# Kernel optimization log

Hardware: AMD Instinct MI355X
Metric: run time of the kernel (lower is better)

Reference implementation:

```python
"""Hybrid bidirectional encoder trunk: DEPTH layers of [half-step SwiGLU FFN] -> [parallel gated merge of three token mixers: bidirectional HGRN2 recurrence, gated short conv, 2-D neighbourhood attention] -> [half-step SwiGLU FFN], then a final RMSNorm.
The same parameters are applied to two request groups:
  x_prompt (BATCH, SEQ, D_MODEL)         -> y_prompt (BATCH, SEQ, D_MODEL)
  x_sample (DEC_BATCH, DEC_SEQ, D_MODEL) -> y_sample (DEC_BATCH, DEC_SEQ, D_MODEL)
Tokens form a grid with row = t // GRID_W, column = t % GRID_W.
"""
import jax, jax.numpy as jnp
from jax import lax
import numpy as np

D_MODEL = 1024
BATCH = 16
SEQ = 2048
DEPTH = 4
DEC_BATCH = 8
DEC_SEQ = 4096

GRID_W = 64
RMS_EPS = 1e-6
F_FLOOR = 1e-30
MASK_VALUE = -1e30
D_FF = 2816
HG_HEADS = 4
HG_DK = 128
HG_DV = 128
HG_KWIDTH = HG_HEADS * HG_DK
HG_WIDTH = HG_HEADS * HG_DV
HG_CHUNK = 64
CV_GROUPS = 4
CV_GROUP_DIM = 128
CV_WIDTH = CV_GROUPS * CV_GROUP_DIM
CONV_K = 3
NA_HEADS = 8
NA_DH = 64
NA_WIDTH = NA_HEADS * NA_DH
NA_KH = 8
NA_KW = 16
NA_QB = 16
NA_NQB = GRID_W // NA_QB
NA_KBW = NA_QB + NA_KW
NA_SCALE = NA_DH ** -0.5
IN_WIDTHS = (HG_KWIDTH, HG_WIDTH, HG_KWIDTH, HG_KWIDTH, HG_WIDTH,
             CV_WIDTH, CV_WIDTH, CV_WIDTH,
             NA_WIDTH, NA_WIDTH, NA_WIDTH,
             D_MODEL, D_MODEL, D_MODEL)
N_IN = sum(IN_WIDTHS)


def rmsnorm(x, gain):
    x32 = x.astype(jnp.float32)
    y = x32 * lax.rsqrt(jnp.mean(x32 * x32, axis=-1, keepdims=True) + RMS_EPS)
    return (y * gain.astype(jnp.float32)).astype(x.dtype)


def swiglu_ffn(x, norm_g, w_gu, w_down):
    h = rmsnorm(x, norm_g) @ w_gu
    a, b = jnp.split(h, 2, axis=-1)
    return (jax.nn.silu(a) * b) @ w_down


def hgrn2_lower_bounds(lb_logits):
    p = jax.nn.softmax(lb_logits.astype(jnp.float32), axis=1)
    return jnp.cumsum(p, axis=1) - p[:, :1]


def hgrn2_gates(z, lb):
    z32 = z.astype(jnp.float32)
    f = lb + (1.0 - lb) * jax.nn.sigmoid(z32)
    logf = jnp.log(jnp.maximum(f, F_FLOOR))
    k = (1.0 - lb) * jax.nn.sigmoid(-z32)
    return k, logf


def hgrn2_chunk_scan(q, k, v, logf):
    B, T, H, DK = q.shape
    DV = v.shape[-1]
    C = HG_CHUNK
    N = T // C

    def to_chunks(a):
        return a.reshape(B, N, C, H, a.shape[-1]).transpose(1, 0, 3, 2, 4)

    tri = jnp.asarray(np.tril(np.ones((C, C), dtype=bool)))[:, :, None]

    def step(S, inp):
        qc, kc, vc, lc = inp
        b = jnp.cumsum(lc, axis=2)
        o_inter = jnp.einsum('bhtk,bhkv->bhtv', qc * jnp.exp(b), S)
        diff = b[:, :, :, None, :] - b[:, :, None, :, :]
        decay = jnp.where(tri, jnp.exp(jnp.where(tri, diff, 0.0)), 0.0)
        A = jnp.einsum('bhtk,bhtsk->bhts', qc, decay * kc[:, :, None, :, :])
        o_intra = jnp.einsum('bhts,bhsv->bhtv', A, vc)
        b_end = b[:, :, -1, :]
        S = jnp.exp(b_end)[..., None] * S + jnp.einsum(
            'bhsk,bhsv->bhkv', kc * jnp.exp(b_end[:, :, None, :] - b), vc)
        return S, o_inter + o_intra

    S0 = jnp.zeros((B, H, DK, DV), jnp.float32)
    _, o = lax.scan(step, S0, (to_chunks(q), to_chunks(k), to_chunks(v), to_chunks(logf)))
    return o.transpose(1, 0, 3, 2, 4).reshape(B, T, H, DV)


def neighbourhood_attention(q, k, v, rpb):
    B, T, H, dh = q.shape
    rows = T // GRID_W
    kh = min(NA_KH, rows)
    qg = q.reshape(B, rows, NA_NQB, NA_QB, H, dh).transpose(1, 0, 2, 3, 4, 5)
    kg = k.reshape(B, rows, GRID_W, H, dh)
    vg = v.reshape(B, rows, GRID_W, H, dh)
    qcol = np.arange(GRID_W).reshape(NA_NQB, NA_QB)
    kstart = np.clip(np.arange(NA_NQB) * NA_QB - NA_KW // 2, 0, GRID_W - NA_KBW)
    kcol = kstart[:, None] + np.arange(NA_KBW)
    cs = np.clip(qcol - NA_KW // 2, 0, GRID_W - NA_KW)
    col_ok = jnp.asarray((kcol[:, None, :] >= cs[..., None]) & (kcol[:, None, :] < cs[..., None] + NA_KW))
    dc = np.clip(kcol[:, None, :] - qcol[..., None] + NA_KW - 1, 0, 2 * NA_KW - 2)
    rpb_col = rpb.astype(jnp.float32)[:, :, dc]

    def one_row(args):
        r, q_row = args
        rs = jnp.clip(r - kh // 2, 0, rows - kh)
        k_win = lax.dynamic_slice_in_dim(kg, rs, kh, axis=1)[:, :, kcol]
        v_win = lax.dynamic_slice_in_dim(vg, rs, kh, axis=1)[:, :, kcol]
        s = jnp.einsum('bjqhd,bajkhd->bhjqak', q_row, k_win).astype(jnp.float32) * NA_SCALE
        dr = rs + jnp.arange(kh) - r + NA_KH - 1
        bias = jnp.take(rpb_col, dr, axis=1).transpose(0, 2, 3, 1, 4)
        s = jnp.where(col_ok[:, :, None, :], s + bias, MASK_VALUE)
        p = jax.nn.softmax(s, axis=(-2, -1))
        o = jnp.einsum('bhjqak,bajkhd->bjqhd', p.astype(v_win.dtype), v_win)
        return o.reshape(B, GRID_W, H * dh)

    out = lax.map(one_row, (jnp.arange(rows), qg))
    return out.transpose(1, 0, 2, 3).reshape(B, T, H * dh)


def hybrid_mixer(u, layer_lb, w_in, hg_out_norm, w_hg_out, conv_w, conv_b, w_cv_out,
                 na_rpb, w_na_out, w_out):
    B, T, _ = u.shape
    proj = u @ w_in
    splits = np.cumsum(IN_WIDTHS)[:-1].tolist()
    (hq, hi, hzf, hzb, hg, ca, cb, cc, nq, nk, nv, g_hg, g_cv, g_na) = jnp.split(proj, splits, axis=-1)

    q = hq.reshape(B, T, HG_HEADS, HG_DK).astype(jnp.float32)
    v = hi.reshape(B, T, HG_HEADS, HG_DV).astype(jnp.float32)
    k_f, logf_f = hgrn2_gates(hzf.reshape(B, T, HG_HEADS, HG_DK), layer_lb[0].reshape(HG_HEADS, HG_DK))
    k_b, logf_b = hgrn2_gates(hzb.reshape(B, T, HG_HEADS, HG_DK), layer_lb[1].reshape(HG_HEADS, HG_DK))
    flip = lambda a: jnp.flip(a, axis=1)
    o = hgrn2_chunk_scan(q, k_f, v, logf_f) + flip(hgrn2_chunk_scan(flip(q), flip(k_b), flip(v), flip(logf_b)))
    o = o * lax.rsqrt(jnp.mean(o * o, axis=-1, keepdims=True) + RMS_EPS) \
        * hg_out_norm.astype(jnp.float32).reshape(HG_HEADS, HG_DV)
    o = o.reshape(B, T, HG_WIDTH) * jax.nn.silu(hg.astype(jnp.float32))
    y_hg = o.astype(u.dtype) @ w_hg_out

    z = cc * ca
    zc = lax.conv_general_dilated(z, conv_w[:, None, :].astype(z.dtype), window_strides=(1,),
                                  padding=((CONV_K // 2, CONV_K // 2),),
                                  dimension_numbers=('NWC', 'WIO', 'NWC'),
                                  feature_group_count=CV_WIDTH)
    y_cv = (cb * (zc + conv_b)) @ w_cv_out

    o_na = neighbourhood_attention(nq.reshape(B, T, NA_HEADS, NA_DH), nk.reshape(B, T, NA_HEADS, NA_DH),
                                   nv.reshape(B, T, NA_HEADS, NA_DH), na_rpb)
    y_na = o_na @ w_na_out

    m = jax.nn.sigmoid(g_hg) * y_hg + jax.nn.sigmoid(g_cv) * y_cv + jax.nn.sigmoid(g_na) * y_na
    return m @ w_out


def run_trunk(x, ffn1_norm, ffn1_w_gu, ffn1_w_down, mix_norm, w_in, hg_lb_logits, hg_out_norm,
              w_hg_out, conv_w, conv_b, w_cv_out, na_rpb, w_na_out, w_out,
              ffn2_norm, ffn2_w_gu, ffn2_w_down, final_norm):
    lb_all = hgrn2_lower_bounds(hg_lb_logits)
    for l in range(DEPTH):
        x = x + 0.5 * swiglu_ffn(x, ffn1_norm[l], ffn1_w_gu[l], ffn1_w_down[l])
        x = x + hybrid_mixer(rmsnorm(x, mix_norm[l]), lb_all[:, l], w_in[l], hg_out_norm[l], w_hg_out[l],
                             conv_w[l], conv_b[l], w_cv_out[l], na_rpb[l], w_na_out[l], w_out[l])
        x = x + 0.5 * swiglu_ffn(x, ffn2_norm[l], ffn2_w_gu[l], ffn2_w_down[l])
    return rmsnorm(x, final_norm)


def setup_inputs(seed: int = 0) -> dict:
    key = jax.random.key(seed)
    ks = jax.random.split(key, 24)
    nrm = lambda k, shape, scale: jax.random.normal(k, shape, jnp.float32) * scale
    L, D = DEPTH, D_MODEL
    return {
        'x_prompt': nrm(ks[0], (BATCH, SEQ, D), 1.0),
        'x_sample': nrm(ks[1], (DEC_BATCH, DEC_SEQ, D), 1.0),
        'ffn1_norm': 1.0 + nrm(ks[2], (L, D), 0.02),
        'ffn1_w_gu': nrm(ks[3], (L, D, 2 * D_FF), D ** -0.5),
        'ffn1_w_down': nrm(ks[4], (L, D_FF, D), D_FF ** -0.5),
        'mix_norm': 1.0 + nrm(ks[5], (L, D), 0.02),
        'w_in': nrm(ks[6], (L, D, N_IN), D ** -0.5),
        'hg_lb_logits': 1.0 + nrm(ks[7], (2, L, HG_KWIDTH), 0.1),
        'hg_out_norm': 1.0 + nrm(ks[8], (L, HG_WIDTH), 0.02),
        'w_hg_out': nrm(ks[9], (L, HG_WIDTH, D), HG_WIDTH ** -0.5),
        'conv_w': nrm(ks[10], (L, CONV_K, CV_WIDTH), CONV_K ** -0.5),
        'conv_b': nrm(ks[11], (L, CV_WIDTH), 0.01),
        'w_cv_out': nrm(ks[12], (L, CV_WIDTH, D), CV_WIDTH ** -0.5),
        'na_rpb': nrm(ks[13], (L, NA_HEADS, 2 * NA_KH - 1, 2 * NA_KW - 1), 0.1),
        'w_na_out': nrm(ks[14], (L, NA_WIDTH, D), NA_WIDTH ** -0.5),
        'w_out': nrm(ks[15], (L, D, D), D ** -0.5),
        'ffn2_norm': 1.0 + nrm(ks[16], (L, D), 0.02),
        'ffn2_w_gu': nrm(ks[17], (L, D, 2 * D_FF), D ** -0.5),
        'ffn2_w_down': nrm(ks[18], (L, D_FF, D), D_FF ** -0.5),
        'final_norm': 1.0 + nrm(ks[19], (D,), 0.02),
    }


def reference(x_prompt, x_sample, ffn1_norm, ffn1_w_gu, ffn1_w_down, mix_norm, w_in, hg_lb_logits,
              hg_out_norm, w_hg_out, conv_w, conv_b, w_cv_out, na_rpb, w_na_out, w_out,
              ffn2_norm, ffn2_w_gu, ffn2_w_down, final_norm):
    y_prompt = run_trunk(x_prompt, ffn1_norm, ffn1_w_gu, ffn1_w_down, mix_norm, w_in, hg_lb_logits,
                         hg_out_norm, w_hg_out, conv_w, conv_b, w_cv_out, na_rpb, w_na_out, w_out,
                         ffn2_norm, ffn2_w_gu, ffn2_w_down, final_norm)
    y_sample = run_trunk(x_sample, ffn1_norm, ffn1_w_gu, ffn1_w_down, mix_norm, w_in, hg_lb_logits,
                         hg_out_norm, w_hg_out, conv_w, conv_b, w_cv_out, na_rpb, w_na_out, w_out,
                         ffn2_norm, ffn2_w_gu, ffn2_w_down, final_norm)
    return (y_prompt, y_sample)
```

## Files before the change

### kernel.hip

```cpp
#include <hip/hip_runtime.h>
#include <hip/hip_cooperative_groups.h>
#include <cstdio>
#include <cstdint>
namespace cg = cooperative_groups;
#ifndef ONE_LAUNCH
#define ONE_LAUNCH 1
#endif
#ifndef REP_HG
#define REP_HG 1
#endif
#ifndef REP_NA
#define REP_NA 1
#endif
#ifndef REP_SYNC
#define REP_SYNC 1
#endif
#ifndef REP_GEMM
#define REP_GEMM 1
#endif
#ifndef REP_M3
#define REP_M3 1
#endif
namespace pg8 {
#define PG8_LAS __attribute__((address_space(3)))
// ... 87 lines not shown
struct EpiProj {
    static constexpr bool PERM = true, AFTER_DRAIN = false;
    bf16_t* PA; bf16_t* PG; const float* ssq;
    __device__ __forceinline__ void operator()(const f32x4 (&acc)[2][2][4][2], const Unit& u, int wr, int wc, int fr, int fq) const {
        const int row0 = u.pm * BM + wr * 64 + fr;
        bf16_t* base; int ld, colt;
        if (u.pn < 22) { base = PA; ld = 5632; colt = u.pn * BM; } else { base = PG; ld = 3072; colt = (u.pn - 22) * BM; }
        const int col0 = colt + wc * 32 + 8 * fq;
#pragma unroll
        for (int ai = 0; ai < 2; ++ai)
#pragma unroll
            for (int m = 0; m < 4; ++m) {
                const int row = row0 + ai * HALF + m * 16; const float rs = row_rs(ssq, row);
#pragma unroll
                for (int bj = 0; bj < 2; ++bj) {
                    const f32x4 v0 = acc[ai][bj][m][0] * rs, v1 = acc[ai][bj][m][1] * rs;
                    u32x4 w; w.x = cvt_pk_bf16(v0[0], v0[1]); w.y = cvt_pk_bf16(v0[2], v0[3]); w.z = cvt_pk_bf16(v1[0], v1[1]); w.w = cvt_pk_bf16(v1[2], v1[3]);
                    *(u32x4*)(base + (size_t)row * ld + col0 + bj * HALF) = w;
                }
                asm volatile("" ::: "memory");
            }
    }
};
template <int I> struct EpiMerge {
    static constexpr bool PERM = true, AFTER_DRAIN = false;
    const bf16_t* PG; bf16_t* MB;
    __device__ __forceinline__ void operator()(const f32x4 (&acc)[2][2][4][2], const Unit& u, int wr, int wc, int fr, int fq) const {
        const int row0 = u.pm * BM + wr * 64 + fr, col0 = u.pn * BM + wc * 32 + 8 * fq;
#pragma unroll
        for (int ai = 0; ai < 2; ++ai)
#pragma unroll
            for (int m = 0; m < 4; ++m) {
                const int row = row0 + ai * HALF + m * 16;
#pragma unroll
                for (int bj = 0; bj < 2; ++bj) {
                    const int col = col0 + bj * HALF;
                    f32x4 g0, g1; unpack8(*(const u32x4*)(PG + (size_t)row * 3072 + I * 1024 + col), g0, g1);
                    f32x4 t0, t1;
#pragma unroll
                    for (int e = 0; e < 4; ++e) { t0[e] = sigm(g0[e]) * acc[ai][bj][m][0][e]; t1[e] = sigm(g1[e]) * acc[ai][bj][m][1][e]; }
                    bf16_t* mp = MB + (size_t)row * 1024 + col;
                    if (I > 0) { f32x4 p0, p1; unpack8(*(const u32x4*)mp, p0, p1); t0 = t0 + p0; t1 = t1 + p1; }
                    u32x4 w; w.x = cvt_pk_bf16(t0[0], t0[1]); w.y = cvt_pk_bf16(t0[2], t0[3]); w.z = cvt_pk_bf16(t1[0], t1[1]); w.w = cvt_pk_bf16(t1[2], t1[3]);
                    *(u32x4*)mp = w;
                }
                asm volatile("" ::: "memory");
            }
    }
};
template <class Epi, class Sched, bool ALIGN_EPI = false, bool SP2 = false>
__device__ __forceinline__ void gemm_phase(PG8_LAS unsigned char* lds, const Gemm g, const Sched& S, const Epi& E) {
    int tid = threadIdx.x; asm volatile("" : "+v"(tid));
    const int wid = __builtin_amdgcn_readfirstlane(tid >> 6), lane = tid & 63, wr = wid >> 2, wc = wid & 3, fr = lane & 15, fq = lane >> 4;
    const int K = g.K, nt = K / BK;
    unsigned voffA[2], voffB[2];
#pragma unroll
    for (int i = 0; i < 2; ++i) { int R, C; stage_rc(tid * 16 + i * 8192, R, C); const int Rb = Epi::PERM ? ((R & ~31) + perm32(R & 31)) : R;
        voffA[i] = (unsigned)(R * K + C) * 2u; voffB[i] = (unsigned)(Rb * K + C) * 2u; }
    const size_t kstep = (size_t)(BK * 2);
    const size_t hstep = (size_t)HALF * K * 2;
    const size_t tstep = 2 * hstep;
    const unsigned ldsw = (unsigned)wid * 1024u;
    const int aoff = lds_byte(wr * 64 + fr, fq * 8), boff = lds_byte(wc * 32 + fr, fq * 8);
#define PG8_SA(b, h) (((b) * 2 + (h)) * HTB)
#define PG8_SB(b, h) ((4 + (b) * 2 + (h)) * HTB)
// ... 92 lines not shown
#undef PG8_SA
#undef PG8_SB
#undef PG8_STAGE
#undef PG8_LDA
#undef PG8_LDB
#undef PG8_MMA
#undef PG8_WAIT_V
#undef PG8_WAIT_L
#undef PG8_BAR
#undef PG8_SCHED
}
}
#define LAS __attribute__((address_space(3)))
typedef unsigned short bf16;
typedef unsigned v4u __attribute__((ext_vector_type(4)));
typedef unsigned v2u __attribute__((ext_vector_type(2)));
typedef short v4i16_t __attribute__((ext_vector_type(4)));
using pg8::f32x4; using pg8::bf16x8; using pg8::cvt_pk_bf16;

constexpr int D = 1024, FF = 2816, NLAYER = 4, TG = 16384, NGROUP = 4, NTHR = 512, NWAVES = 8;
constexpr int PA_LD = 5632, PG_LD = 3072;
constexpr int C_HQ = 0, C_HI = 512, C_HZF = 1024, C_HZB = 1536, C_HG = 2048, C_CA = 2560, C_CB = 3072, C_CC = 3584, C_NQ = 4096, C_NK = 4608, C_NV = 5120;
constexpr size_t MiB = 1u << 20;
constexpr size_t WS_CTL = 0, CTL_BYTES = 1 * MiB, WS_W = 1 * MiB, WS_XB = 221 * MiB, WS_SSQ = 253 * MiB, WS_PA = 254 * MiB, WS_PG = 430 * MiB, WS_ONA = 526 * MiB, WS_OD = 542 * MiB, WS_SCR = 574 * MiB, WS_END = 664 * MiB;
constexpr size_t OFF_GU1 = 0, OFF_D1 = 5767168, OFF_IN = 8650752, OFF_HG = 17563648, OFF_CV = 18087936, OFF_NA = 18612224, OFF_OUT = 19136512, OFF_GU2 = 20185088, OFF_D2 = 25952256, LAYER_EL = 28835840;
constexpr int LDS_BYTES = 147456, LDS_MISC = 147456 - 64;
constexpr int PH_PER_GROUP = 1 + NLAYER * 10 + 1;
constexpr int CW_BAR = 4096;

__device__ __forceinline__ unsigned f2bf(float f) { unsigned u = __float_as_uint(f); return (u + 0x7fffu + ((u >> 16) & 1u)) >> 16; }
__device__ __forceinline__ float bf2f(unsigned b) { return __uint_as_float(b << 16); }
__device__ __forceinline__ float bflo(unsigned w) { return __uint_as_float(w << 16); }
__device__ __forceinline__ float bfhi(unsigned w) { return __uint_as_float(w & 0xffff0000u); }
__device__ __forceinline__ float sigm(float v) { return __builtin_amdgcn_rcpf(1.0f + __expf(-v)); }
__device__ __forceinline__ float wave_sum(float v) {
#pragma unroll
    for (int o = 1; o < 64; o <<= 1) v += __shfl_xor(v, o);
    return v;
}

__device__ __forceinline__ void cvt_item(const float* W, int K, int N, bf16* WT, const float* gain, bool permgu, LAS float* scr, int item, int lane) {
    const int nblk = N / 32, kb = item / nblk, nb = item % nblk, k0 = 64 * kb, n0 = 32 * nb;
#pragma unroll 8
    for (int i = 0; i < 32; ++i) { const int kk = 2 * i + (lane >> 5); const float g = gain ? gain[k0 + kk] : 1.0f; scr[kk * 33 + (lane & 31)] = W[(size_t)(k0 + kk) * N + n0 + (lane & 31)] * g; }
    asm volatile("s_waitcnt lgkmcnt(0)" ::: "memory");
    int dn0 = n0;
    if (permgu) { const int half = n0 >= FF ? 1 : 0; const int j = n0 - half * FF; dn0 = (j >> 7) * 256 + half * 128 + (j & 127); }
    const int c = lane & 7;
#pragma unroll
    for (int j = 0; j < 4; ++j) { const int n = (lane >> 3) + 8 * j; const LAS float* s = scr + (8 * c) * 33 + n;
// ... 52 lines not shown
        const float eq = __expf(fminf(bt - r, 80.f)), ek = __expf(fminf(r - bt, 80.f));
        const unsigned qb = f2bf(bf2f(qr[i]) * eq), kb = f2bf(kv[i] * ek);
        const int tau = 16 * tq + i;
        QT[tau * 136 + k] = (bf16)qb; KT[tau * 136 + k] = (bf16)kb;
        if (i & 1) kpk[i >> 1] |= kb << 16; else kpk[i >> 1] = kb;
    }
    *(LAS v4u*)(KTT + k * 72 + 16 * tq) = (v4u){kpk[0], kpk[1], kpk[2], kpk[3]};
    *(LAS v4u*)(KTT + k * 72 + 16 * tq + 8) = (v4u){kpk[4], kpk[5], kpk[6], kpk[7]};
    if (tq == 0) { ER[k] = __expf(r); EE[k] = __expf(bend - r); }
    __syncthreads();
#pragma unroll
    for (int e = 0; e < 2; ++e) { const int id = wave * 2 + e, tt = id >> 2, st = id & 3;
        f32x4 a = (f32x4){0.f, 0.f, 0.f, 0.f};
        if (st <= tt) a = mma_lds<128>(a, QT + tt * 16 * 136, 136, KT + st * 16 * 136, 136, lane);
#pragma unroll
        for (int i = 0; i < 4; ++i) { const int t = tt * 16 + quad * 4 + i, s = st * 16 + c16; const float val = (st <= tt && s <= t) ? a[i] : 0.f; AM[t * 72 + s] = (bf16)f2bf(val); } }
    __syncthreads();
    unsigned char* dst = SCR + (size_t)item * HP_BLK;
#pragma unroll
    for (int j = 0; j < 6; ++j) { const int idx = tid + 512 * j; if (idx < HP_BLK / 16) *(v4u*)(dst + (size_t)idx * 16) = *(const LAS v4u*)(lds + idx * 16); }
    __syncthreads();
}

template <int NVT> __device__ __forceinline__ void hg_scan_item(LAS unsigned char* lds, const bf16* PA, const unsigned char* SCR, bf16* OD, int item, int T, int tid) {
    constexpr int NVS = 8 / NVT, VW = 16 * NVT, VTHR = 128 * NVT, VSH = (NVT == 2) ? 2 : 1;
    const int lane = tid & 63, wave = __builtin_amdgcn_readfirstlane(tid >> 6), c16 = lane & 15, quad = lane >> 4;
    const int vs = item % NVS, sd = item / NVS, dir = sd & 1, h = (sd >> 1) & 3, seq = sd >> 3;
    const int base = seq * T, nchunk = T / 64;
    const unsigned char* blk = SCR + (size_t)sd * nchunk * HP_BLK;
    const bf16* vsrc = PA + C_HI + h * 128 + vs * VW + (tid & (VW / 8 - 1)) * 8;
    bf16* odst = OD + (size_t)dir * TG * 512 + h * 128 + vs * VW;
    v4u pre[6]; v4u vr = {0u, 0u, 0u, 0u}; f32x4 erv, eev;
#define HG_ROW(tau) (base + (dir ? (T - 1 - (tau)) : (tau)))
#define HS_LOAD(c) do { const unsigned char* bp = blk + (size_t)(c) * HP_BLK; \
        _Pragma("unroll") for (int j = 0; j < 6; ++j) { const int idx = tid + 512 * j; if (idx < HP_BLK / 16) pre[j] = *(const v4u*)(bp + (size_t)idx * 16); } \
        erv = *(const f32x4*)(bp + HP_ER + (wave * 16 + quad * 4) * 4); eev = *(const f32x4*)(bp + HP_EE + (wave * 16 + quad * 4) * 4); \
        if (tid < VTHR) vr = *(const v4u*)(vsrc + (size_t)HG_ROW((c) * 64 + (tid >> VSH)) * PA_LD); } while (0)
    HS_LOAD(0);
    f32x4 accS[NVT];
#pragma unroll
    for (int e = 0; e < NVT; ++e) accS[e] = (f32x4){0.f, 0.f, 0.f, 0.f};
    for (int c = 0; c < nchunk; ++c) {
        LAS unsigned char* B = lds + (c & 1) * HS_BUF;
        LAS bf16* QT = (LAS bf16*)(B + HP_QT); LAS bf16* KTT = (LAS bf16*)(B + HP_KTT); LAS bf16* AM = (LAS bf16*)(B + HP_AM);
        LAS bf16* VT = (LAS bf16*)(B + HS_VT); LAS bf16* STt = (LAS bf16*)(B + HS_ST);
#pragma unroll
        for (int j = 0; j < 6; ++j) { const int idx = tid + 512 * j; if (idx < HP_BLK / 16) *(LAS v4u*)(B + idx * 16) = pre[j]; }
        if (tid < VTHR) { const int s = tid >> VSH, vq = tid & (VW / 8 - 1);
            VT[(vq * 8 + 0) * 72 + s] = (bf16)(vr.x & 0xffffu); VT[(vq * 8 + 1) * 72 + s] = (bf16)(vr.x >> 16);
            VT[(vq * 8 + 2) * 72 + s] = (bf16)(vr.y & 0xffffu); VT[(vq * 8 + 3) * 72 + s] = (bf16)(vr.y >> 16);
            VT[(vq * 8 + 4) * 72 + s] = (bf16)(vr.z & 0xffffu); VT[(vq * 8 + 5) * 72 + s] = (bf16)(vr.z >> 16);
            VT[(vq * 8 + 6) * 72 + s] = (bf16)(vr.w & 0xffffu); VT[(vq * 8 + 7) * 72 + s] = (bf16)(vr.w >> 16); }
        f32x4 sp[NVT]; const f32x4 ee_c = eev;
#pragma unroll
        for (int e = 0; e < NVT; ++e) { sp[e] = accS[e] * erv; v2u w; w.x = cvt_pk_bf16(sp[e][0], sp[e][1]); w.y = cvt_pk_bf16(sp[e][2], sp[e][3]);
            *(LAS v2u*)(STt + (e * 16 + c16) * 136 + wave * 16 + quad * 4) = w; }
        if (c + 1 < nchunk) HS_LOAD(c + 1);
        __syncthreads();
        if ((wave >> 2) < NVT) { const int tt = wave & 3, vt = wave >> 2; f32x4 o = (f32x4){0.f, 0.f, 0.f, 0.f};
          o = mma_lds<128>(o, QT + tt * 16 * 136, 136, STt + vt * 16 * 136, 136, lane);
          o = mma_lds<64>(o, AM + tt * 16 * 72, 72, VT + vt * 16 * 72, 72, lane);
#pragma unroll
          for (int i = 0; i < 4; ++i) { const int tau = c * 64 + tt * 16 + quad * 4 + i; odst[(size_t)HG_ROW(tau) * 512 + vt * 16 + c16] = (bf16)f2bf(o[i]); } }
#pragma unroll
        for (int e = 0; e < NVT; ++e) { f32x4 t = mma_lds<64>(sp[e], KTT + wave * 16 * 72, 72, VT + e * 16 * 72, 72, lane); accS[e] = t * ee_c; }
    }
    __syncthreads();
#undef HG_ROW
#undef HS_LOAD
}

__device__ __forceinline__ void na_item(LAS unsigned char* lds, const bf16* PA, const float* rpb, bf16* ONA, int item, int T, int tid) {
    const int lane = tid & 63, h = __builtin_amdgcn_readfirstlane(tid >> 6), c16 = lane & 15, quad = lane >> 4;
    const int ips = T / 16, seq = item / ips, rem = item % ips, r = rem >> 2, j = rem & 3;
    const int rows = T / 64, rs = min(max(r - 4, 0), rows - 8), kstart = (j == 0) ? 0 : (j == 1) ? 8 : (j == 2) ? 24 : 32;
    const int base = seq * T, qtok = base + r * 64 + 16 * j + c16;
    const bf16* qp = PA + (size_t)qtok * PA_LD + C_NQ + h * 64 + quad * 8;
    const bf16x8 Qb0 = *(const bf16x8*)qp, Qb1 = *(const bf16x8*)(qp + 32);
    const int qcol = 16 * j + c16, cs = min(max(qcol - 8, 0), 48);
    v4u vbuf[8];
#define NA_VLOAD(qd) do { _Pragma("unroll") for (int it = 0; it < 8; ++it) { const int idx = it * 64 + lane, key = idx >> 3, dg = idx & 7; \
        const int tok = base + (rs + 2 * (qd) + (key >> 5)) * 64 + kstart + (key & 31); vbuf[it] = *(const v4u*)(PA + (size_t)tok * PA_LD + C_NV + h * 64 + dg * 8); } } while (0)
    NA_VLOAD(0);
    const float* rp = rpb + h * 465;
    f32x4 sacc[16]; float mx = -3e38f;
    int dcv[8]; bool okv[8];
// ... 114 lines not shown
        } else {
            XB_SPIN(xb_ld(&bar[XB_XGEN(b.x)]) == gen, bar);
            __builtin_amdgcn_fence(__ATOMIC_ACQUIRE, "agent");
            asm volatile("s_waitcnt vmcnt(0)" ::: "memory");
        }
    }
    __syncthreads();
}
struct Args { const float* in[20]; float* out; unsigned char* ws; int ph_lo, ph_hi; };
enum { K_CVT = 0, K_G0, K_UP, K_RES, K_M1, K_M2A, K_M2B, K_M3, K_M4, K_GF };

__global__ void __launch_bounds__(NTHR, 2) mk_fwd(Args args) {
    extern __shared__ __attribute__((aligned(16))) unsigned char lds_raw[];
    LAS unsigned char* lds = (LAS unsigned char*)lds_raw;
    cg::grid_group grid = cg::this_grid();
    const int hi = args.ph_hi;
    { volatile LAS unsigned* st0 = (volatile LAS unsigned*)(lds + LDS_MISC + 32); if (threadIdx.x < 2) st0[threadIdx.x] = 0u; __syncthreads(); }
    XcdBarrier xbar = xcd_barrier_post((unsigned*)(args.ws + WS_CTL) + CW_BAR, (volatile LAS unsigned*)(lds + LDS_MISC + 32));
    for (int ph = args.ph_lo; ph < hi; ++ph) {
        int bid = blockIdx.x, G = gridDim.x; asm volatile("" : "+s"(bid), "+s"(G));
        int tid = threadIdx.x; asm volatile("" : "+v"(tid));
        const int lane = tid & 63, wave = __builtin_amdgcn_readfirstlane(tid >> 6);
        const int gw = bid * NWAVES + wave, NGW = G * NWAVES;
        int kind, g = 0, l = 0, s = 0;
        if (ph == 0) kind = K_CVT;
        else { const int q = ph - 1; g = q / PH_PER_GROUP; const int r = q % PH_PER_GROUP;
            if (r == 0) kind = K_G0; else if (r == PH_PER_GROUP - 1) kind = K_GF;
            else { l = (r - 1) / 10; s = (r - 1) % 10;
                kind = (s == 0 || s == 8) ? K_UP : (s == 1 || s == 9 || s == 7) ? K_RES : (s == 2) ? K_M1 : (s == 3) ? K_M2A : (s == 4) ? K_M2B : (s == 5) ? K_M3 : K_M4; } }
        unsigned char* ws = args.ws;
        bf16* XB = (bf16*)(ws + WS_XB); float* SSQ = (float*)(ws + WS_SSQ);
        bf16* PA = (bf16*)(ws + WS_PA); bf16* PG = (bf16*)(ws + WS_PG);
        bf16* OHG = (bf16*)(ws + WS_SCR); bf16* OCV = OHG + (size_t)TG * 512; bf16* ONA = (bf16*)(ws + WS_ONA);
        bf16* OD = (bf16*)(ws + WS_OD); unsigned char* SCR = ws + WS_SCR;
        const bf16* Wl = (const bf16*)(ws + WS_W) + (size_t)l * LAYER_EL;
        const int T = g < 2 ? 2048 : 4096;
        float* X = args.out + (size_t)g * TG * D;

        if (kind == K_CVT) {
            LAS float* scr = (LAS float*)(lds + wave * 16384);
            constexpr int I_GU = 16 * 176, I_DN = 44 * 32, I_IN = 16 * 272, I_MX = 8 * 32, I_OUT = 16 * 32;
            constexpr int I_LAYER = 2 * I_GU + 2 * I_DN + I_IN + 3 * I_MX + I_OUT;
            for (int it = gw; it < NLAYER * I_LAYER; it += NGW) {
                const int ll = it / I_LAYER; int r = it % I_LAYER; bf16* Wd = (bf16*)(ws + WS_W) + (size_t)ll * LAYER_EL;
                const float* src; const float* gain = nullptr; int K, N; size_t off; bool perm = false;
                if (r < I_GU) { src = args.in[3] + (size_t)ll * D * 2 * FF; K = D; N = 2 * FF; off = OFF_GU1; gain = args.in[2] + ll * D; perm = true; }
                else if ((r -= I_GU) < I_DN) { src = args.in[4] + (size_t)ll * FF * D; K = FF; N = D; off = OFF_D1; }
                else if ((r -= I_DN) < I_IN) { src = args.in[6] + (size_t)ll * D * 8704; K = D; N = 8704; off = OFF_IN; gain = args.in[5] + ll * D; }
                else if ((r -= I_IN) < I_MX) { src = args.in[9] + (size_t)ll * 512 * D; K = 512; N = D; off = OFF_HG; }
                else if ((r -= I_MX) < I_MX) { src = args.in[12] + (size_t)ll * 512 * D; K = 512; N = D; off = OFF_CV; }
                else if ((r -= I_MX) < I_MX) { src = args.in[14] + (size_t)ll * 512 * D; K = 512; N = D; off = OFF_NA; }
                else if ((r -= I_MX) < I_OUT) { src = args.in[15] + (size_t)ll * D * D; K = D; N = D; off = OFF_OUT; }
                else if ((r -= I_OUT) < I_GU) { src = args.in[17] + (size_t)ll * D * 2 * FF; K = D; N = 2 * FF; off = OFF_GU2; gain = args.in[16] + ll * D; perm = true; }
                else { r -= I_GU; src = args.in[18] + (size_t)ll * FF * D; K = FF; N = D; off = OFF_D2; }
                cvt_item(src, K, N, Wd + off, gain, perm, scr, r, lane);
            }
        } else if (kind == K_G0) {
            const float* xin = (g < 2 ? args.in[0] : args.in[1]) + (size_t)(g & 1) * TG * D;
            for (int row = gw; row < TG; row += NGW) {
                const f32x4* xr = (const f32x4*)(xin + (size_t)row * D) + lane; v2u* bo = (v2u*)(XB + (size_t)row * D) + lane;
                float ss = 0.f;
#pragma unroll
                for (int j = 0; j < 4; ++j) { const f32x4 v = xr[64 * j]; v2u w; w.x = cvt_pk_bf16(v[0], v[1]); w.y = cvt_pk_bf16(v[2], v[3]); bo[64 * j] = w; ss += (v[0] * v[0] + v[1] * v[1]) + (v[2] * v[2] + v[3] * v[3]); }
                ss = wave_sum(ss);
                if (lane < 16) SSQ[(size_t)row * 16 + lane] = lane == 0 ? ss : 0.f;
            }
        } else if (kind == K_UP) {
            pg8::Gemm gm{XB, Wl + (s == 8 ? OFF_GU2 : OFF_GU1), TG, 2 * FF, D}; pg8::StaticOrder S; S.init(TG, 2 * FF, G, bid);
            pg8::EpiSwiGLU E{PA, SSQ};
#ifndef NO_UP
            for (int rep = 0; rep < REP_GEMM; ++rep) pg8::gemm_phase<pg8::EpiSwiGLU, pg8::StaticOrder, true, true>(lds, gm, S, E);
#endif
        } else if (kind == K_RES) {
            const int K = (s == 7) ? D : FF; const size_t off = (s == 7) ? OFF_OUT : (s == 1 ? OFF_D1 : OFF_D2);
            pg8::Gemm gm{PA, Wl + off, TG, D, K}; pg8::StaticOrder S; S.init(TG, D, G, bid);
            pg8::EpiRes E{XB, SSQ, (s == 7) ? 1.0f : 0.5f};
#ifndef NO_RES
            pg8::gemm_phase<pg8::EpiRes, pg8::StaticOrder, true, true>(lds, gm, S, E);
#endif
        } else if (kind == K_M1) {
            pg8::Gemm gm{XB, Wl + OFF_IN, TG, 8704, D}; pg8::StaticOrder S; S.init(TG, 8704, G, bid);
            pg8::EpiProj E{PA, PG, SSQ};
#ifndef NO_PROJ
            for (int rep = 0; rep < REP_GEMM; ++rep) pg8::gemm_phase<pg8::EpiProj, pg8::StaticOrder, true, true>(lds, gm, S, E);
#endif
        } else if (kind == K_M2A) {
#ifndef NO_HG
            { const int nP = (TG / 64) * 8;
              for (int rep = 0; rep < REP_HG; ++rep) for (int it = bid; it < nP; it += G) hg_prep_item(lds, PA, SCR, args.in[7], l, it, T, tid); }
#endif
            const float* rpb = args.in[13] + (size_t)l * 8 * 465;
            const int vcu = (G % 8 == 0) ? (bid % 8) * (G / 8) + bid / 8 : bid;
            const int nNA = TG / 16, ipb = (nNA + G - 1) / G;
            for (int rep = 0; rep < REP_NA; ++rep)
                for (int q = 0; q < ipb; ++q) { const int it = vcu * ipb + q; if (it < nNA) {
#ifndef NO_NA
                    na_item(lds, PA, rpb, ONA, it, T, tid);
#endif
                    __syncthreads(); } }
        } else if (kind == K_M2B) {
#ifndef NO_HG
            for (int rep = 0; rep < REP_HG; ++rep) {
                if (g < 2) { for (int it = bid; it < 256; it += G) hg_scan_item<2>(lds, PA, SCR, OD, it, T, tid); }
                else       { for (int it = bid; it < 256; it += G) hg_scan_item<1>(lds, PA, SCR, OD, it, T, tid); }
            }
#endif
        } else if (kind == K_M3) {
            const float* gno = args.in[8] + l * 512; const float* cw = args.in[10] + l * 3 * 512; const float* cbias = args.in[11] + l * 512;
            const int c0 = lane * 8;
            for (int rep = 0; rep < REP_M3; ++rep) for (int row = gw; row < TG; row += NGW) {
                const v4u fw = *(const v4u*)(OD + (size_t)row * 512 + c0), bw = *(const v4u*)(OD + (size_t)TG * 512 + (size_t)row * 512 + c0);
                float o[8] = {bflo(fw.x) + bflo(bw.x), bfhi(fw.x) + bfhi(bw.x), bflo(fw.y) + bflo(bw.y), bfhi(fw.y) + bfhi(bw.y), bflo(fw.z) + bflo(bw.z), bfhi(fw.z) + bfhi(bw.z), bflo(fw.w) + bflo(bw.w), bfhi(fw.w) + bfhi(bw.w)};
                float ss = 0.f;
#pragma unroll
                for (int e = 0; e < 8; ++e) ss += o[e] * o[e];
                ss += __shfl_xor(ss, 1); ss += __shfl_xor(ss, 2); ss += __shfl_xor(ss, 4); ss += __shfl_xor(ss, 8);
                const float rs = __builtin_amdgcn_rsqf(ss * (1.0f / 128.0f) + 1e-6f);
                const bf16* prow = PA + (size_t)row * PA_LD;
                const v4u hgw = *(const v4u*)(prow + C_HG + c0);
                const float hgv[8] = {bflo(hgw.x), bfhi(hgw.x), bflo(hgw.y), bfhi(hgw.y), bflo(hgw.z), bfhi(hgw.z), bflo(hgw.w), bfhi(hgw.w)};
                const f32x4 gn0 = *(const f32x4*)(gno + c0), gn1 = *(const f32x4*)(gno + c0 + 4);
                const float gn[8] = {gn0[0], gn0[1], gn0[2], gn0[3], gn1[0], gn1[1], gn1[2], gn1[3]};
                float r8[8];
#pragma unroll
                for (int e = 0; e < 8; ++e) r8[e] = o[e] * rs * gn[e] * (hgv[e] * sigm(hgv[e]));
                v4u wo; wo.x = cvt_pk_bf16(r8[0], r8[1]); wo.y = cvt_pk_bf16(r8[2], r8[3]); wo.z = cvt_pk_bf16(r8[4], r8[5]); wo.w = cvt_pk_bf16(r8[6], r8[7]);
                *(v4u*)(OHG + (size_t)row * 512 + c0) = wo;
                const int tl = row & (T - 1);
                const v4u a1 = *(const v4u*)(prow + C_CA + c0), c1 = *(const v4u*)(prow + C_CC + c0), bb = *(const v4u*)(prow + C_CB + c0);
                v4u a0 = {0u, 0u, 0u, 0u}, cc0 = a0, a2 = a0, cc2 = a0;
                if (tl > 0) { a0 = *(const v4u*)(prow - PA_LD + C_CA + c0); cc0 = *(const v4u*)(prow - PA_LD + C_CC + c0); }
                if (tl < T - 1) { a2 = *(const v4u*)(prow + PA_LD + C_CA + c0); cc2 = *(const v4u*)(prow + PA_LD + C_CC + c0); }
                const float zm[8] = {bflo(a0.x) * bflo(cc0.x), bfhi(a0.x) * bfhi(cc0.x), bflo(a0.y) * bflo(cc0.y), bfhi(a0.y) * bfhi(cc0.y), bflo(a0.z) * bflo(cc0.z), bfhi(a0.z) * bfhi(cc0.z), bflo(a0.w) * bflo(cc0.w), bfhi(a0.w) * bfhi(cc0.w)};
                const float zc[8] = {bflo(a1.x) * bflo(c1.x), bfhi(a1.x) * bfhi(c1.x), bflo(a1.y) * bflo(c1.y), bfhi(a1.y) * bfhi(c1.y), bflo(a1.z) * bflo(c1.z), bfhi(a1.z) * bfhi(c1.z), bflo(a1.w) * bflo(c1.w), bfhi(a1.w) * bfhi(c1.w)};
                const float zp[8] = {bflo(a2.x) * bflo(cc2.x), bfhi(a2.x) * bfhi(cc2.x), bflo(a2.y) * bflo(cc2.y), bfhi(a2.y) * bfhi(cc2.y), bflo(a2.z) * bflo(cc2.z), bfhi(a2.z) * bfhi(cc2.z), bflo(a2.w) * bflo(cc2.w), bfhi(a2.w) * bfhi(cc2.w)};
                const float cbv[8] = {bflo(bb.x), bfhi(bb.x), bflo(bb.y), bfhi(bb.y), bflo(bb.z), bfhi(bb.z), bflo(bb.w), bfhi(bb.w)};
                const f32x4 w00 = *(const f32x4*)(cw + c0), w01 = *(const f32x4*)(cw + c0 + 4), w10 = *(const f32x4*)(cw + 512 + c0), w11 = *(const f32x4*)(cw + 512 + c0 + 4);
                const f32x4 w20 = *(const f32x4*)(cw + 1024 + c0), w21 = *(const f32x4*)(cw + 1024 + c0 + 4), bs0 = *(const f32x4*)(cbias + c0), bs1 = *(const f32x4*)(cbias + c0 + 4);
#pragma unroll
                for (int e = 0; e < 4; ++e) { r8[e] = cbv[e] * (w00[e] * zm[e] + w10[e] * zc[e] + w20[e] * zp[e] + bs0[e]); r8[4 + e] = cbv[4 + e] * (w01[e] * zm[4 + e] + w11[e] * zc[4 + e] + w21[e] * zp[4 + e] + bs1[e]); }
                wo.x = cvt_pk_bf16(r8[0], r8[1]); wo.y = cvt_pk_bf16(r8[2], r8[3]); wo.z = cvt_pk_bf16(r8[4], r8[5]); wo.w = cvt_pk_bf16(r8[6], r8[7]);
                *(v4u*)(OCV + (size_t)row * 512 + c0) = wo;
            }
        } else if (kind == K_M4) {
            pg8::StaticOrder S; S.init(TG, D, G, bid);
            { pg8::Gemm gm{OHG, Wl + OFF_HG, TG, D, 512}; pg8::EpiMerge<0> E{PG, PA};
#ifndef NO_MERGE
            pg8::gemm_phase<pg8::EpiMerge<0>, pg8::StaticOrder, true, true>(lds, gm, S, E);
#endif
            }
            { pg8::Gemm gm{OCV, Wl + OFF_CV, TG, D, 512}; pg8::EpiMerge<1> E{PG, PA};
#ifndef NO_MERGE
            pg8::gemm_phase<pg8::EpiMerge<1>, pg8::StaticOrder, true, true>(lds, gm, S, E);
#endif
            }
            { pg8::Gemm gm{ONA, Wl + OFF_NA, TG, D, 512}; pg8::EpiMerge<2> E{PG, PA};
#ifndef NO_MERGE
            pg8::gemm_phase<pg8::EpiMerge<2>, pg8::StaticOrder, true, true>(lds, gm, S, E);
#endif
            }
        } else {
            const f32x4* fg = (const f32x4*)args.in[19] + lane;
            for (int row = gw; row < TG; row += NGW) {
                const float rs = pg8::row_rs(SSQ, row);
                f32x4* xo = (f32x4*)(X + (size_t)row * D) + lane; const v2u* bi = (const v2u*)(XB + (size_t)row * D) + lane;
#pragma unroll
                for (int j = 0; j < 4; ++j) { const v2u w = bi[64 * j]; const f32x4 v = {bflo(w.x), bfhi(w.x), bflo(w.y), bfhi(w.y)}; xo[64 * j] = v * fg[64 * j] * rs; }
            }
        }
        if (ph + 1 < hi) { for (int rep = 0; rep < REP_SYNC; ++rep) { if (ph == 0) grid.sync(); else xcd_barrier(xbar); } }
    }
}
constexpr int N_PHASES = 1 + NGROUP * PH_PER_GROUP;

extern "C" void kernel_launch(void* const* d_in, const int* in_sizes, int n_in, void* d_out, int out_size, void* d_ws, size_t ws_size, hipStream_t stream) {
    static int grid = 0;
    if (grid == 0) {
        if (n_in != 20 || ws_size < WS_END) { fprintf(stderr, "kernel_launch: unexpected n_in %d / ws %zu\n", n_in, ws_size); grid = -1; return; }
        int dev = 0, cus = 0, per_cu = 0;
        hipGetDevice(&dev); hipDeviceGetAttribute(&cus, hipDeviceAttributeMultiprocessorCount, dev);
        hipFuncSetAttribute((const void*)mk_fwd, hipFuncAttributeMaxDynamicSharedMemorySize, LDS_BYTES);
        hipOccupancyMaxActiveBlocksPerMultiprocessor(&per_cu, (const void*)mk_fwd, NTHR, LDS_BYTES);
        if (per_cu < 1) per_cu = 1;
        grid = cus * per_cu;
        (void)hipGetLastError();
    }
    if (grid < 0) return;
    hipMemsetAsync((char*)d_ws + WS_CTL, 0, CTL_BYTES, stream);
    Args a{};
    for (int i = 0; i < 20; ++i) a.in[i] = (const float*)d_in[i];
    a.out = (float*)d_out; a.ws = (unsigned char*)d_ws;
#if ONE_LAUNCH
    a.ph_lo = 0; a.ph_hi = N_PHASES;
    void* kargs[] = {&a};
    hipError_t e = hipLaunchCooperativeKernel((const void*)mk_fwd, dim3(grid), dim3(NTHR), kargs, LDS_BYTES, stream);
    if (e != hipSuccess) fprintf(stderr, "cooperative launch failed: %s (grid %d)\n", hipGetErrorString(e), grid);
// ... 5 lines not shown
```

Measured before the change: 20.71 ms.

## Batch token groups in pairs for FFN GEMMs and fuse three merge GEMMs into one phase

Token groups are now processed in pairs of the same sequence length. The FFN up and down GEMMs run over the doubled M, while the mixer stages still run per group, so there are fewer phases and barriers and each FFN GEMM is larger. The three merge projection GEMMs are fused into one gemm_phase with an interleaving order that sends each tile to its weight slice, and accumulation into the merge buffer depends on the mixer index. HGRN scan outputs are written into unused PA columns instead of a separate buffer, and the scan items are remapped across XCDs. Risks include ordering hazards in the read-modify-write accumulation of the fused merge and the reuse of PA columns that still hold live data.

```diff
diff --git a/kernel.hip b/kernel.hip
--- a/kernel.hip
+++ b/kernel.hip
@@ -133,11 +133,19 @@
             }
     }
 };
-template <int I> struct EpiMerge {
+struct MergeOrder {
+    StaticOrder so;
+    __device__ void init(int M, int N, int G_, int c_) { so.init(M, N, G_, c_); }
+    __device__ bool next(int i, Unit& u) const { Unit b; if (!so.next(i / 3, b)) return false; const int m = i % 3, w = (m == 0) ? 2 : m - 1; u.pm = b.pm + 64 * m; u.pn = b.pn + 4 * w; return true; }
+    __device__ __forceinline__ void a_ready(const Unit&) const {}
+    __device__ __forceinline__ void done(const Unit&) const {}
+};
+struct EpiMerge {
     static constexpr bool PERM = true, AFTER_DRAIN = false;
     const bf16_t* PG; bf16_t* MB;
     __device__ __forceinline__ void operator()(const f32x4 (&acc)[2][2][4][2], const Unit& u, int wr, int wc, int fr, int fq) const {
-        const int row0 = u.pm * BM + wr * 64 + fr, col0 = u.pn * BM + wc * 32 + 8 * fq;
+        const int m_ = u.pm >> 6, pm = u.pm & 63, w_ = u.pn >> 2, pn = u.pn & 3;
+        const int row0 = pm * BM + wr * 64 + fr, col0 = pn * BM + wc * 32 + 8 * fq;
 #pragma unroll
         for (int ai = 0; ai < 2; ++ai)
 #pragma unroll
@@ -146,12 +154,12 @@
 #pragma unroll
                 for (int bj = 0; bj < 2; ++bj) {
                     const int col = col0 + bj * HALF;
-                    f32x4 g0, g1; unpack8(*(const u32x4*)(PG + (size_t)row * 3072 + I * 1024 + col), g0, g1);
+                    f32x4 g0, g1; unpack8(*(const u32x4*)(PG + (size_t)row * 3072 + w_ * 1024 + col), g0, g1);
                     f32x4 t0, t1;
 #pragma unroll
                     for (int e = 0; e < 4; ++e) { t0[e] = sigm(g0[e]) * acc[ai][bj][m][0][e]; t1[e] = sigm(g1[e]) * acc[ai][bj][m][1][e]; }
                     bf16_t* mp = MB + (size_t)row * 1024 + col;
-                    if (I > 0) { f32x4 p0, p1; unpack8(*(const u32x4*)mp, p0, p1); t0 = t0 + p0; t1 = t1 + p1; }
+                    if (m_ > 0) { f32x4 p0, p1; unpack8(*(const u32x4*)mp, p0, p1); t0 = t0 + p0; t1 = t1 + p1; }
                     u32x4 w; w.x = cvt_pk_bf16(t0[0], t0[1]); w.y = cvt_pk_bf16(t0[2], t0[3]); w.z = cvt_pk_bf16(t1[0], t1[1]); w.w = cvt_pk_bf16(t1[2], t1[3]);
                     *(u32x4*)mp = w;
                 }
@@ -290,10 +298,10 @@
 constexpr int PA_LD = 5632, PG_LD = 3072;
 constexpr int C_HQ = 0, C_HI = 512, C_HZF = 1024, C_HZB = 1536, C_HG = 2048, C_CA = 2560, C_CB = 3072, C_CC = 3584, C_NQ = 4096, C_NK = 4608, C_NV = 5120;
 constexpr size_t MiB = 1u << 20;
-constexpr size_t WS_CTL = 0, CTL_BYTES = 1 * MiB, WS_W = 1 * MiB, WS_XB = 221 * MiB, WS_SSQ = 253 * MiB, WS_PA = 254 * MiB, WS_PG = 430 * MiB, WS_ONA = 526 * MiB, WS_OD = 542 * MiB, WS_SCR = 574 * MiB, WS_END = 664 * MiB;
+constexpr size_t WS_CTL = 0, CTL_BYTES = 1 * MiB, WS_W = 1 * MiB, WS_XB = 221 * MiB, WS_SSQ = 285 * MiB, WS_PA = 287 * MiB, WS_PG = 463 * MiB, WS_ONA = 559 * MiB, WS_SCR = 575 * MiB, WS_END = 665 * MiB;
 constexpr size_t OFF_GU1 = 0, OFF_D1 = 5767168, OFF_IN = 8650752, OFF_HG = 17563648, OFF_CV = 18087936, OFF_NA = 18612224, OFF_OUT = 19136512, OFF_GU2 = 20185088, OFF_D2 = 25952256, LAYER_EL = 28835840;
 constexpr int LDS_BYTES = 147456, LDS_MISC = 147456 - 64;
-constexpr int PH_PER_GROUP = 1 + NLAYER * 10 + 1;
+constexpr int PH_PER_PAIR = 1 + NLAYER * 16 + 1;
 constexpr int CW_BAR = 4096;
 
 __device__ __forceinline__ unsigned f2bf(float f) { unsigned u = __float_as_uint(f); return (u + 0x7fffu + ((u >> 16) & 1u)) >> 16; }
@@ -392,14 +400,14 @@
     __syncthreads();
 }
 
-template <int NVT> __device__ __forceinline__ void hg_scan_item(LAS unsigned char* lds, const bf16* PA, const unsigned char* SCR, bf16* OD, int item, int T, int tid) {
+template <int NVT> __device__ __forceinline__ void hg_scan_item(LAS unsigned char* lds, bf16* PA, const unsigned char* SCR, int item, int T, int tid) {
     constexpr int NVS = 8 / NVT, VW = 16 * NVT, VTHR = 128 * NVT, VSH = (NVT == 2) ? 2 : 1;
     const int lane = tid & 63, wave = __builtin_amdgcn_readfirstlane(tid >> 6), c16 = lane & 15, quad = lane >> 4;
     const int vs = item % NVS, sd = item / NVS, dir = sd & 1, h = (sd >> 1) & 3, seq = sd >> 3;
     const int base = seq * T, nchunk = T / 64;
     const unsigned char* blk = SCR + (size_t)sd * nchunk * HP_BLK;
     const bf16* vsrc = PA + C_HI + h * 128 + vs * VW + (tid & (VW / 8 - 1)) * 8;
-    bf16* odst = OD + (size_t)dir * TG * 512 + h * 128 + vs * VW;
+    bf16* odst = PA + (dir ? C_HZF : C_HQ) + h * 128 + vs * VW;
     v4u pre[6]; v4u vr = {0u, 0u, 0u, 0u}; f32x4 erv, eev;
 #define HG_ROW(tau) (base + (dir ? (T - 1 - (tau)) : (tau)))
 #define HS_LOAD(c) do { const unsigned char* bp = blk + (size_t)(c) * HP_BLK; \
@@ -431,7 +439,7 @@
           o = mma_lds<128>(o, QT + tt * 16 * 136, 136, STt + vt * 16 * 136, 136, lane);
           o = mma_lds<64>(o, AM + tt * 16 * 72, 72, VT + vt * 16 * 72, 72, lane);
 #pragma unroll
-          for (int i = 0; i < 4; ++i) { const int tau = c * 64 + tt * 16 + quad * 4 + i; odst[(size_t)HG_ROW(tau) * 512 + vt * 16 + c16] = (bf16)f2bf(o[i]); } }
+          for (int i = 0; i < 4; ++i) { const int tau = c * 64 + tt * 16 + quad * 4 + i; odst[(size_t)HG_ROW(tau) * PA_LD + vt * 16 + c16] = (bf16)f2bf(o[i]); } }
 #pragma unroll
         for (int e = 0; e < NVT; ++e) { f32x4 t = mma_lds<64>(sp[e], KTT + wave * 16 * 72, 72, VT + e * 16 * 72, 72, lane); accS[e] = t * ee_c; }
     }
@@ -592,20 +600,24 @@
         int tid = threadIdx.x; asm volatile("" : "+v"(tid));
         const int lane = tid & 63, wave = __builtin_amdgcn_readfirstlane(tid >> 6);
         const int gw = bid * NWAVES + wave, NGW = G * NWAVES;
-        int kind, g = 0, l = 0, s = 0;
+        int kind, pr = 0, l = 0, s = 0, g2 = 0;
         if (ph == 0) kind = K_CVT;
-        else { const int q = ph - 1; g = q / PH_PER_GROUP; const int r = q % PH_PER_GROUP;
-            if (r == 0) kind = K_G0; else if (r == PH_PER_GROUP - 1) kind = K_GF;
-            else { l = (r - 1) / 10; s = (r - 1) % 10;
-                kind = (s == 0 || s == 8) ? K_UP : (s == 1 || s == 9 || s == 7) ? K_RES : (s == 2) ? K_M1 : (s == 3) ? K_M2A : (s == 4) ? K_M2B : (s == 5) ? K_M3 : K_M4; } }
+        else { const int q = ph - 1; pr = q / PH_PER_PAIR; const int r = q % PH_PER_PAIR;
+            if (r == 0) kind = K_G0; else if (r == PH_PER_PAIR - 1) kind = K_GF;
+            else { l = (r - 1) / 16; s = (r - 1) % 16;
+                if (s == 0 || s == 14) kind = K_UP; else if (s == 1 || s == 15) kind = K_RES;
+                else { g2 = (s - 2) / 6; const int t = (s - 2) % 6; kind = (t == 0) ? K_M1 : (t == 1) ? K_M2A : (t == 2) ? K_M2B : (t == 3) ? K_M3 : (t == 4) ? K_M4 : K_RES; } } }
+        const bool mix = (s >= 2 && s <= 13);
         unsigned char* ws = args.ws;
-        bf16* XB = (bf16*)(ws + WS_XB); float* SSQ = (float*)(ws + WS_SSQ);
+        bf16* XBp = (bf16*)(ws + WS_XB); float* SSQp = (float*)(ws + WS_SSQ);
+        bf16* XB = XBp + (size_t)g2 * TG * D; float* SSQ = SSQp + (size_t)g2 * TG * 16;
         bf16* PA = (bf16*)(ws + WS_PA); bf16* PG = (bf16*)(ws + WS_PG);
-        bf16* OHG = (bf16*)(ws + WS_SCR); bf16* OCV = OHG + (size_t)TG * 512; bf16* ONA = (bf16*)(ws + WS_ONA);
-        bf16* OD = (bf16*)(ws + WS_OD); unsigned char* SCR = ws + WS_SCR;
+        bf16* ONA = (bf16*)(ws + WS_ONA); bf16* OHG = ONA + (size_t)TG * 512; bf16* OCV = OHG + (size_t)TG * 512;
+        unsigned char* SCR = ws + WS_SCR;
         const bf16* Wl = (const bf16*)(ws + WS_W) + (size_t)l * LAYER_EL;
-        const int T = g < 2 ? 2048 : 4096;
-        float* X = args.out + (size_t)g * TG * D;
+        const int T = pr == 0 ? 2048 : 4096;
+        const int g = pr * 2 + g2;
+        float* X = args.out + (size_t)pr * 2 * TG * D;
 
         if (kind == K_CVT) {
             LAS float* scr = (LAS float*)(lds + wave * 16384);
@@ -626,25 +638,25 @@
                 cvt_item(src, K, N, Wd + off, gain, perm, scr, r, lane);
             }
         } else if (kind == K_G0) {
-            const float* xin = (g < 2 ? args.in[0] : args.in[1]) + (size_t)(g & 1) * TG * D;
-            for (int row = gw; row < TG; row += NGW) {
-                const f32x4* xr = (const f32x4*)(xin + (size_t)row * D) + lane; v2u* bo = (v2u*)(XB + (size_t)row * D) + lane;
+            const float* xin = pr == 0 ? args.in[0] : args.in[1];
+            for (int row = gw; row < 2 * TG; row += NGW) {
+                const f32x4* xr = (const f32x4*)(xin + (size_t)row * D) + lane; v2u* bo = (v2u*)(XBp + (size_t)row * D) + lane;
                 float ss = 0.f;
 #pragma unroll
                 for (int j = 0; j < 4; ++j) { const f32x4 v = xr[64 * j]; v2u w; w.x = cvt_pk_bf16(v[0], v[1]); w.y = cvt_pk_bf16(v[2], v[3]); bo[64 * j] = w; ss += (v[0] * v[0] + v[1] * v[1]) + (v[2] * v[2] + v[3] * v[3]); }
                 ss = wave_sum(ss);
-                if (lane < 16) SSQ[(size_t)row * 16 + lane] = lane == 0 ? ss : 0.f;
+                if (lane < 16) SSQp[(size_t)row * 16 + lane] = lane == 0 ? ss : 0.f;
             }
         } else if (kind == K_UP) {
-            pg8::Gemm gm{XB, Wl + (s == 8 ? OFF_GU2 : OFF_GU1), TG, 2 * FF, D}; pg8::StaticOrder S; S.init(TG, 2 * FF, G, bid);
-            pg8::EpiSwiGLU E{PA, SSQ};
+            pg8::Gemm gm{XBp, Wl + (s == 14 ? OFF_GU2 : OFF_GU1), 2 * TG, 2 * FF, D}; pg8::StaticOrder S; S.init(2 * TG, 2 * FF, G, bid);
+            pg8::EpiSwiGLU E{PA, SSQp};
 #ifndef NO_UP
             for (int rep = 0; rep < REP_GEMM; ++rep) pg8::gemm_phase<pg8::EpiSwiGLU, pg8::StaticOrder, true, true>(lds, gm, S, E);
 #endif
         } else if (kind == K_RES) {
-            const int K = (s == 7) ? D : FF; const size_t off = (s == 7) ? OFF_OUT : (s == 1 ? OFF_D1 : OFF_D2);
-            pg8::Gemm gm{PA, Wl + off, TG, D, K}; pg8::StaticOrder S; S.init(TG, D, G, bid);
-            pg8::EpiRes E{XB, SSQ, (s == 7) ? 1.0f : 0.5f};
+            const int K = mix ? D : FF, Mr = mix ? TG : 2 * TG; const size_t off = mix ? OFF_OUT : (s == 1 ? OFF_D1 : OFF_D2);
+            pg8::Gemm gm{PA, Wl + off, Mr, D, K}; pg8::StaticOrder S; S.init(Mr, D, G, bid);
+            pg8::EpiRes E{mix ? XB : XBp, mix ? SSQ : SSQp, mix ? 1.0f : 0.5f};
 #ifndef NO_RES
             pg8::gemm_phase<pg8::EpiRes, pg8::StaticOrder, true, true>(lds, gm, S, E);
 #endif
@@ -670,23 +682,24 @@
                     __syncthreads(); } }
         } else if (kind == K_M2B) {
 #ifndef NO_HG
+            const int vcu2 = (G % 8 == 0) ? (bid % 8) * (G / 8) + bid / 8 : bid;
             for (int rep = 0; rep < REP_HG; ++rep) {
-                if (g < 2) { for (int it = bid; it < 256; it += G) hg_scan_item<2>(lds, PA, SCR, OD, it, T, tid); }
-                else       { for (int it = bid; it < 256; it += G) hg_scan_item<1>(lds, PA, SCR, OD, it, T, tid); }
+                if (pr == 0) { for (int it = vcu2; it < 256; it += G) hg_scan_item<2>(lds, PA, SCR, it, T, tid); }
+                else       { for (int it = vcu2; it < 256; it += G) hg_scan_item<1>(lds, PA, SCR, it, T, tid); }
             }
 #endif
         } else if (kind == K_M3) {
             const float* gno = args.in[8] + l * 512; const float* cw = args.in[10] + l * 3 * 512; const float* cbias = args.in[11] + l * 512;
             const int c0 = lane * 8;
             for (int rep = 0; rep < REP_M3; ++rep) for (int row = gw; row < TG; row += NGW) {
-                const v4u fw = *(const v4u*)(OD + (size_t)row * 512 + c0), bw = *(const v4u*)(OD + (size_t)TG * 512 + (size_t)row * 512 + c0);
+                const bf16* prow = PA + (size_t)row * PA_LD;
+                const v4u fw = *(const v4u*)(prow + C_HQ + c0), bw = *(const v4u*)(prow + C_HZF + c0);
                 float o[8] = {bflo(fw.x) + bflo(bw.x), bfhi(fw.x) + bfhi(bw.x), bflo(fw.y) + bflo(bw.y), bfhi(fw.y) + bfhi(bw.y), bflo(fw.z) + bflo(bw.z), bfhi(fw.z) + bfhi(bw.z), bflo(fw.w) + bflo(bw.w), bfhi(fw.w) + bfhi(bw.w)};
                 float ss = 0.f;
 #pragma unroll
                 for (int e = 0; e < 8; ++e) ss += o[e] * o[e];
                 ss += __shfl_xor(ss, 1); ss += __shfl_xor(ss, 2); ss += __shfl_xor(ss, 4); ss += __shfl_xor(ss, 8);
                 const float rs = __builtin_amdgcn_rsqf(ss * (1.0f / 128.0f) + 1e-6f);
-                const bf16* prow = PA + (size_t)row * PA_LD;
                 const v4u hgw = *(const v4u*)(prow + C_HG + c0);
                 const float hgv[8] = {bflo(hgw.x), bfhi(hgw.x), bflo(hgw.y), bfhi(hgw.y), bflo(hgw.z), bfhi(hgw.z), bflo(hgw.w), bfhi(hgw.w)};
                 const f32x4 gn0 = *(const f32x4*)(gno + c0), gn1 = *(const f32x4*)(gno + c0 + 4);
@@ -713,27 +726,16 @@
                 *(v4u*)(OCV + (size_t)row * 512 + c0) = wo;
             }
         } else if (kind == K_M4) {
-            pg8::StaticOrder S; S.init(TG, D, G, bid);
-            { pg8::Gemm gm{OHG, Wl + OFF_HG, TG, D, 512}; pg8::EpiMerge<0> E{PG, PA};
+            pg8::Gemm gm{ONA, Wl + OFF_HG, 3 * TG, 3 * D, 512}; pg8::MergeOrder S; S.init(TG, D, G, bid);
+            pg8::EpiMerge E{PG, PA};
 #ifndef NO_MERGE
-            pg8::gemm_phase<pg8::EpiMerge<0>, pg8::StaticOrder, true, true>(lds, gm, S, E);
-#endif
-            }
-            { pg8::Gemm gm{OCV, Wl + OFF_CV, TG, D, 512}; pg8::EpiMerge<1> E{PG, PA};
-#ifndef NO_MERGE
-            pg8::gemm_phase<pg8::EpiMerge<1>, pg8::StaticOrder, true, true>(lds, gm, S, E);
-#endif
-            }
-            { pg8::Gemm gm{ONA, Wl + OFF_NA, TG, D, 512}; pg8::EpiMerge<2> E{PG, PA};
-#ifndef NO_MERGE
-            pg8::gemm_phase<pg8::EpiMerge<2>, pg8::StaticOrder, true, true>(lds, gm, S, E);
-#endif
-            }
+            pg8::gemm_phase<pg8::EpiMerge, pg8::MergeOrder, true, true>(lds, gm, S, E);
+#endif
         } else {
             const f32x4* fg = (const f32x4*)args.in[19] + lane;
-            for (int row = gw; row < TG; row += NGW) {
-                const float rs = pg8::row_rs(SSQ, row);
-                f32x4* xo = (f32x4*)(X + (size_t)row * D) + lane; const v2u* bi = (const v2u*)(XB + (size_t)row * D) + lane;
+            for (int row = gw; row < 2 * TG; row += NGW) {
+                const float rs = pg8::row_rs(SSQp, row);
+                f32x4* xo = (f32x4*)(X + (size_t)row * D) + lane; const v2u* bi = (const v2u*)(XBp + (size_t)row * D) + lane;
 #pragma unroll
                 for (int j = 0; j < 4; ++j) { const v2u w = bi[64 * j]; const f32x4 v = {bflo(w.x), bfhi(w.x), bflo(w.y), bfhi(w.y)}; xo[64 * j] = v * fg[64 * j] * rs; }
             }
@@ -741,7 +743,7 @@
         if (ph + 1 < hi) { for (int rep = 0; rep < REP_SYNC; ++rep) { if (ph == 0) grid.sync(); else xcd_barrier(xbar); } }
     }
 }
-constexpr int N_PHASES = 1 + NGROUP * PH_PER_GROUP;
+constexpr int N_PHASES = 1 + 2 * PH_PER_PAIR;
 
 extern "C" void kernel_launch(void* const* d_in, const int* in_sizes, int n_in, void* d_out, int out_size, void* d_ws, size_t ws_size, hipStream_t stream) {
     static int grid = 0;
```

Measured after the change: 20.44 ms. Within noise of the previous version (-1.3%).
